# Kernel tuning notes

Hardware: AMD Instinct MI355X
Metric: run time of the kernel (lower is better)

Reference implementation:

```python
import math
import jax, jax.numpy as jnp
from jax import lax

D_MODEL = 1024
BATCH = 4
SEQ = 8192
DEPTH = 2

GRID_W = 64
CTX_LEN = 256
Q_BLOCK = 128
ROPE_BASE = 10000.0
LN_EPS = 1e-6
RMS_EPS = 1e-6
DN_ALPHA = (2 * DEPTH) ** 0.25
DN_BETA = (8 * DEPTH) ** -0.25
FOURIER_GROUPS = 4
FOURIER_GROUP_DIM = D_MODEL // 8
FOURIER_WIDTH = FOURIER_GROUPS * FOURIER_GROUP_DIM
MLA_HEADS = 8
MLA_Q_LORA = D_MODEL // 4
MLA_KV_LORA = D_MODEL // 4
MLA_NOPE = 64
MLA_ROPE = 32
MLA_V = 64
MLA_SCALE = (MLA_NOPE + MLA_ROPE) ** -0.5
MLA_IN_WIDTH = FOURIER_WIDTH + MLA_Q_LORA + MLA_KV_LORA + MLA_ROPE
DIFF_HEADS = 8
DIFF_HEAD_DIM = 64
DIFF_QK_WIDTH = DIFF_HEADS * 2 * DIFF_HEAD_DIM
DIFF_V_WIDTH = DIFF_HEADS * 2 * DIFF_HEAD_DIM
DIFF_SCALE = DIFF_HEAD_DIM ** -0.5
FF_HIDDEN = int(math.ceil(8 * D_MODEL / 3 / 256)) * 256


def layer_norm(x, g=None, b=None):
    xf = x.astype(jnp.float32)
    mu = jnp.mean(xf, axis=-1, keepdims=True)
    var = jnp.mean(jnp.square(xf - mu), axis=-1, keepdims=True)
    y = (xf - mu) * lax.rsqrt(var + LN_EPS)
    if g is not None:
        y = y * g.astype(jnp.float32) + b.astype(jnp.float32)
    return y.astype(x.dtype)


def rms_norm(x, g):
    xf = x.astype(jnp.float32)
    y = xf * lax.rsqrt(jnp.mean(jnp.square(xf), axis=-1, keepdims=True) + RMS_EPS) * g.astype(jnp.float32)
    return y.astype(x.dtype)


def axial_rope(x, rows, cols):
    quarter = x.shape[-1] // 4
    inv = 1.0 / (ROPE_BASE ** (jnp.arange(quarter, dtype=jnp.float32) / quarter))
    bshape = (x.shape[1],) + (1,) * (x.ndim - 3) + (quarter,)
    xf = x.astype(jnp.float32)
    outs = []
    for pos, xh in ((rows, xf[..., :2 * quarter]), (cols, xf[..., 2 * quarter:])):
        ang = (pos.astype(jnp.float32)[:, None] * inv).reshape(bshape)
        cos, sin = jnp.cos(ang), jnp.sin(ang)
        x1, x2 = xh[..., :quarter], xh[..., quarter:]
        outs += [x1 * cos - x2 * sin, x1 * sin + x2 * cos]
    return jnp.concatenate(outs, axis=-1).astype(x.dtype)


def to_blocks(a):
    b, s = a.shape[0], a.shape[1]
    return jnp.moveaxis(a.reshape((b, s // Q_BLOCK, Q_BLOCK) + a.shape[2:]), 1, 0)


def from_blocks(o):
    nb, b, blk = o.shape[0], o.shape[1], o.shape[2]
    return jnp.moveaxis(o, 0, 1).reshape((b, nb * blk) + o.shape[3:])


def fourier_mix(u):
    b, n, _ = u.shape
    z = u.astype(jnp.float32).reshape(b, n, FOURIER_GROUPS, FOURIER_GROUP_DIM)
    z = jnp.fft.fft2(z, axes=(1, 3), norm='ortho').real
    return z.reshape(b, n, FOURIER_WIDTH).astype(u.dtype)


def mla_attend(qn, qr, kn, kr, v):
    s = jnp.einsum('bqhd,bkhd->bhqk', qn, kn) + jnp.einsum('bqhr,bkr->bhqk', qr, kr)
    p = jax.nn.softmax(s.astype(jnp.float32) * MLA_SCALE, axis=-1).astype(v.dtype)
    return jnp.einsum('bhqk,bkhd->bqhd', p, v)


def diff_attend(q, k, v, lam):
    s = jnp.einsum('bqhcd,bkhcd->bhcqk', q, k).astype(jnp.float32) * DIFF_SCALE
    p = jax.nn.softmax(s, axis=-1)
    a = (p[:, :, 0] - lam * p[:, :, 1]).astype(v.dtype)
    return jnp.einsum('bhqk,bkhe->bqhe', a, v)


def swiglu(h, w_gate, w_up, w_down):
    return (jax.nn.silu(h @ w_gate) * (h @ w_up)) @ w_down


def mixer_fourier_mla(h, hc, rows, cols, w_in, q_norm, w_uq, kv_norm, w_ukv, w_out, need_ctx):
    def project(z):
        b, n, _ = z.shape
        u = z @ w_in
        o1 = FOURIER_WIDTH
        o2 = o1 + MLA_Q_LORA
        o3 = o2 + MLA_KV_LORA
        f, cq, ckv, kr = u[..., :o1], u[..., o1:o2], u[..., o2:o3], u[..., o3:]
        q = (rms_norm(cq, q_norm) @ w_uq).reshape(b, n, MLA_HEADS, MLA_NOPE + MLA_ROPE)
        kv = (rms_norm(ckv, kv_norm) @ w_ukv).reshape(b, n, MLA_HEADS, MLA_NOPE + MLA_V)
        return f, q[..., :MLA_NOPE], q[..., MLA_NOPE:], kv[..., :MLA_NOPE], kv[..., MLA_NOPE:], kr

    b, s, _ = h.shape
    f, qn, qr, kn, v, kr = project(h)
    qr = axial_rope(qr, rows, cols)
    kr = axial_rope(kr, rows, cols)
    fc, qnc, qrc, knc, vc, krc = project(hc)
    kn_all = jnp.concatenate([knc, kn], axis=1)
    kr_all = jnp.concatenate([krc, kr], axis=1)
    v_all = jnp.concatenate([vc, v], axis=1)
    att = from_blocks(lax.map(lambda qb: mla_attend(qb[0], qb[1], kn_all, kr_all, v_all),
                              (to_blocks(qn), to_blocks(qr))))
    y = jnp.concatenate([fourier_mix(f), att.reshape(b, s, MLA_HEADS * MLA_V)], axis=-1) @ w_out
    yc = None
    if need_ctx:
        attc = mla_attend(qnc, qrc, knc, krc, vc)
        yc = jnp.concatenate([fourier_mix(fc), attc.reshape(b, hc.shape[1], MLA_HEADS * MLA_V)], axis=-1) @ w_out
    return y, yc


def mixer_diff(h, hc, rows, cols, w_in, lambda_q1, lambda_k1, lambda_q2, lambda_k2, subln, w_out,
               lambda_init, need_ctx):
    def project(z):
        b, n, _ = z.shape
        u = z @ w_in
        q = u[..., :DIFF_QK_WIDTH].reshape(b, n, DIFF_HEADS, 2, DIFF_HEAD_DIM)
        k = u[..., DIFF_QK_WIDTH:2 * DIFF_QK_WIDTH].reshape(b, n, DIFF_HEADS, 2, DIFF_HEAD_DIM)
        v = u[..., 2 * DIFF_QK_WIDTH:].reshape(b, n, DIFF_HEADS, 2 * DIFF_HEAD_DIM)
        return q, k, v

    def finish(o):
        b, n = o.shape[0], o.shape[1]
        o = rms_norm(o, subln) * (1.0 - lambda_init)
        return o.reshape(b, n, DIFF_V_WIDTH) @ w_out

    f32 = jnp.float32
    lam = (jnp.exp(jnp.sum(lambda_q1.astype(f32) * lambda_k1.astype(f32)))
           - jnp.exp(jnp.sum(lambda_q2.astype(f32) * lambda_k2.astype(f32))) + lambda_init)
    q, k, v = project(h)
    q = axial_rope(q, rows, cols)
    k = axial_rope(k, rows, cols)
    qc, kc, vc = project(hc)
    k_all = jnp.concatenate([kc, k], axis=1)
    v_all = jnp.concatenate([vc, v], axis=1)
    att = from_blocks(lax.map(lambda qb: diff_attend(qb, k_all, v_all, lam), to_blocks(q)))
    y = finish(att)
    yc = finish(diff_attend(qc, kc, vc, lam)) if need_ctx else None
    return y, yc


def setup_inputs(seed: int = 0) -> dict:
    key = jax.random.key(seed)
    ks = iter(jax.random.split(key, 48))

    def nrm(shape, scale):
        return jax.random.normal(next(ks), shape, jnp.float32) * scale

    def gain(n):
        return 1.0 + nrm((n,), 0.02)

    d = D_MODEL
    inp = {}
    inp['x'] = nrm((BATCH, SEQ, d), 1.0)
    inp['c'] = nrm((BATCH, d), 1.0)
    inp['ctx'] = nrm((BATCH, CTX_LEN, d), 1.0)
    inp['c_ctx'] = nrm((d,), 1.0)
    inp['l0_w_mod'] = nrm((d, 6 * d), 0.5 * d ** -0.5)
    inp['l0_b_mod'] = nrm((6 * d,), 0.02)
    inp['l0_w_in'] = nrm((d, MLA_IN_WIDTH), d ** -0.5)
    inp['l0_q_norm'] = gain(MLA_Q_LORA)
    inp['l0_w_uq'] = nrm((MLA_Q_LORA, MLA_HEADS * (MLA_NOPE + MLA_ROPE)), MLA_Q_LORA ** -0.5)
    inp['l0_kv_norm'] = gain(MLA_KV_LORA)
    inp['l0_w_ukv'] = nrm((MLA_KV_LORA, MLA_HEADS * (MLA_NOPE + MLA_V)), MLA_KV_LORA ** -0.5)
    inp['l0_w_out'] = nrm((FOURIER_WIDTH + MLA_HEADS * MLA_V, d), DN_BETA * (FOURIER_WIDTH + MLA_HEADS * MLA_V) ** -0.5)
    inp['l0_ln1_g'] = gain(d)
    inp['l0_ln1_b'] = nrm((d,), 0.02)
    inp['l0_w_gate'] = nrm((d, FF_HIDDEN), d ** -0.5)
    inp['l0_w_up'] = nrm((d, FF_HIDDEN), d ** -0.5)
    inp['l0_w_down'] = nrm((FF_HIDDEN, d), DN_BETA * FF_HIDDEN ** -0.5)
    inp['l0_ln2_g'] = gain(d)
    inp['l0_ln2_b'] = nrm((d,), 0.02)
    inp['l1_w_mod'] = nrm((d, 6 * d), 0.5 * d ** -0.5)
    inp['l1_b_mod'] = nrm((6 * d,), 0.02)
    inp['l1_w_in'] = nrm((d, 2 * DIFF_QK_WIDTH + DIFF_V_WIDTH), d ** -0.5)
    inp['l1_lambda_q1'] = nrm((DIFF_HEAD_DIM,), 0.1)
    inp['l1_lambda_k1'] = nrm((DIFF_HEAD_DIM,), 0.1)
    inp['l1_lambda_q2'] = nrm((DIFF_HEAD_DIM,), 0.1)
    inp['l1_lambda_k2'] = nrm((DIFF_HEAD_DIM,), 0.1)
    inp['l1_subln'] = gain(2 * DIFF_HEAD_DIM)
    inp['l1_w_out'] = nrm((DIFF_V_WIDTH, d), DN_BETA * DIFF_V_WIDTH ** -0.5)
    inp['l1_ln1_g'] = gain(d)
    inp['l1_ln1_b'] = nrm((d,), 0.02)
    inp['l1_w_gate'] = nrm((d, FF_HIDDEN), d ** -0.5)
    inp['l1_w_up'] = nrm((d, FF_HIDDEN), d ** -0.5)
    inp['l1_w_down'] = nrm((FF_HIDDEN, d), DN_BETA * FF_HIDDEN ** -0.5)
    inp['l1_ln2_g'] = gain(d)
    inp['l1_ln2_b'] = nrm((d,), 0.02)
    return inp


def reference(x, c, ctx, c_ctx,
              l0_w_mod, l0_b_mod, l0_w_in, l0_q_norm, l0_w_uq, l0_kv_norm, l0_w_ukv, l0_w_out,
              l0_ln1_g, l0_ln1_b, l0_w_gate, l0_w_up, l0_w_down, l0_ln2_g, l0_ln2_b,
              l1_w_mod, l1_b_mod, l1_w_in, l1_lambda_q1, l1_lambda_k1, l1_lambda_q2, l1_lambda_k2,
              l1_subln, l1_w_out, l1_ln1_g, l1_ln1_b, l1_w_gate, l1_w_up, l1_w_down, l1_ln2_g, l1_ln2_b):
    s = x.shape[1]
    ROWS = s // GRID_W
    rows = jnp.repeat(jnp.arange(ROWS, dtype=jnp.int32), GRID_W)
    cols = jnp.tile(jnp.arange(GRID_W, dtype=jnp.int32), ROWS)

    layers = [
        dict(w_mod=l0_w_mod, b_mod=l0_b_mod, ln1_g=l0_ln1_g, ln1_b=l0_ln1_b, w_gate=l0_w_gate,
             w_up=l0_w_up, w_down=l0_w_down, ln2_g=l0_ln2_g, ln2_b=l0_ln2_b,
             mix=(l0_w_in, l0_q_norm, l0_w_uq, l0_kv_norm, l0_w_ukv, l0_w_out)),
        dict(w_mod=l1_w_mod, b_mod=l1_b_mod, ln1_g=l1_ln1_g, ln1_b=l1_ln1_b, w_gate=l1_w_gate,
             w_up=l1_w_up, w_down=l1_w_down, ln2_g=l1_ln2_g, ln2_b=l1_ln2_b,
             mix=(l1_w_in, l1_lambda_q1, l1_lambda_k1, l1_lambda_q2, l1_lambda_k2, l1_subln, l1_w_out)),
    ]

    xc = ctx
    for i in range(DEPTH):
        p = layers[i]
        need_ctx = i < DEPTH - 1
        sh1, sc1, g1, sh2, sc2, g2 = jnp.split(jax.nn.silu(c)[:, None, :] @ p['w_mod'] + p['b_mod'], 6, axis=-1)
        csh1, csc1, cg1, csh2, csc2, cg2 = jnp.split(jax.nn.silu(c_ctx) @ p['w_mod'] + p['b_mod'], 6, axis=-1)
        h = layer_norm(x) * (1.0 + sc1) + sh1
        hc = layer_norm(xc) * (1.0 + csc1) + csh1
        if i % 2 == 0:
            y, yc = mixer_fourier_mla(h, hc, rows, cols, *p['mix'], need_ctx)
        else:
            lambda_init = 0.8 - 0.6 * math.exp(-0.3 * i)
            y, yc = mixer_diff(h, hc, rows, cols, *p['mix'], lambda_init, need_ctx)
        x = layer_norm(DN_ALPHA * x + g1 * y, p['ln1_g'], p['ln1_b'])
        h = layer_norm(x) * (1.0 + sc2) + sh2
        x = layer_norm(DN_ALPHA * x + g2 * swiglu(h, p['w_gate'], p['w_up'], p['w_down']), p['ln2_g'], p['ln2_b'])
        if need_ctx:
            xc = layer_norm(DN_ALPHA * xc + cg1 * yc, p['ln1_g'], p['ln1_b'])
# ... rest of the reference not shown
```

## Files before the change

### kernel.hip

```cpp
#include <hip/hip_runtime.h>
#include <hip/hip_cooperative_groups.h>
#include <cstdio>
#include <cstdint>
namespace cg = cooperative_groups;

#ifndef MK_MULTI
#define MK_MULTI 0
#endif

#define DI __device__ __forceinline__
#define LAS __attribute__((address_space(3)))
typedef unsigned short bf16_t;
typedef short bf16x8 __attribute__((ext_vector_type(8)));
typedef float f32x4 __attribute__((ext_vector_type(4)));
typedef float f32x2 __attribute__((ext_vector_type(2)));
typedef float f32x16 __attribute__((ext_vector_type(16)));
typedef unsigned u32x4 __attribute__((ext_vector_type(4)));
typedef unsigned u32x2 __attribute__((ext_vector_type(2)));
typedef __bf16 bf16x2_t __attribute__((ext_vector_type(2)));

constexpr int DM = 1024, NB = 4, SEQ = 8192, CTX = 256, TPB = SEQ + CTX  , ROWS = NB * TPB  , FF = 2816;
constexpr int NRT = ROWS / 256;
constexpr float LN_EPS = 1e-6f, RMS_EPS = 1e-6f;
constexpr float DN_ALPHA = 1.41421356237f;
// ... 194 lines not shown
    for (;;) {
        const bool has_next = S.next(ui + 1, nxt);
        const char* nA = has_next ? (const char*)g.A + ((size_t)nxt.pb * g.a_bs) * 2 + (size_t)nxt.pm * tstepA : cA;
        const char* nB = has_next ? (const char*)g.Bt + ((size_t)nxt.pb * g.b_bs) * 2 + (size_t)nxt.pn * tstepB : cB;
        for (int t = 0; t < nt; t += 2) {
            const bool last = (t == nt - 2);
            const char* a1 = cA + OFFA(t + 1);
            const char* a2 = last ? nA : cA + OFFA(t + 2); const char* b2 = last ? nB : cB + OFFB(t + 2);
            const char* a3 = last ? nA + OFFA(1) : cA + OFFA(t + 3); const char* b3 = last ? nB + OFFB(1) : cB + OFFB(t + 3);
            PG8_LDB(B0, 0, 0); PG8_LDB(B1, 0, 1); PG8_SCHED; PG8_LDA(At, 0, 0); PG8_STAGE(PG8_SA(1, 1), a1 + hstepA, voffA);
            PG8_WAIT_V(8); PG8_WAIT_L(0); PG8_BAR; PG8_MMA(0, 0, At, B0); PG8_MMA(0, 1, At, B1); PG8_BAR; PG8_SCHED;
            PG8_LDA(At, 0, 1); PG8_STAGE(PG8_SB(0, 0), b2, voffB); PG8_STAGE(PG8_SB(0, 1), b2 + hstepB, voffB); PG8_STAGE(PG8_SA(0, 0), a2, voffA);
            PG8_WAIT_V(8); PG8_WAIT_L(0); PG8_BAR; PG8_MMA(1, 0, At, B0); PG8_MMA(1, 1, At, B1); PG8_BAR; PG8_SCHED;
            PG8_LDB(B0, 1, 0); PG8_LDB(B1, 1, 1); PG8_SCHED; PG8_LDA(At, 1, 0); PG8_STAGE(PG8_SA(0, 1), a2 + hstepA, voffA);
            PG8_WAIT_V(8); PG8_WAIT_L(0); PG8_BAR; PG8_MMA(0, 0, At, B0); PG8_MMA(0, 1, At, B1); PG8_BAR; PG8_SCHED;
            PG8_LDA(At, 1, 1); PG8_STAGE(PG8_SB(1, 0), b3, voffB); PG8_STAGE(PG8_SB(1, 1), b3 + hstepB, voffB); PG8_STAGE(PG8_SA(1, 0), a3, voffA);
            PG8_WAIT_V(8); PG8_WAIT_L(0); PG8_BAR; PG8_MMA(1, 0, At, B0); PG8_MMA(1, 1, At, B1); PG8_BAR; PG8_SCHED;
        }
        if (wr == 0) PG8_BAR;
        E(acc, cur, wr, wc, fr, fq);
        if (!has_next) break;
#pragma unroll
        for (int a = 0; a < 2; ++a)
#pragma unroll
            for (int b = 0; b < 2; ++b)
#pragma unroll
                for (int m = 0; m < 4; ++m)
#pragma unroll
                    for (int n = 0; n < 2; ++n) acc[a][b][m][n] = (f32x4){0.f, 0.f, 0.f, 0.f};
        cur = nxt; cA = nA; cB = nB; ++ui;
        if (wr == 1) PG8_BAR;
    }
    PG8_WAIT_V(0);
    PG8_BAR;
#undef OFFA
#undef OFFB
#undef PG8_SA
#undef PG8_SB
#undef PG8_STAGE
#undef PG8_LDA
#undef PG8_LDB
#undef PG8_MMA
#undef PG8_WAIT_V
#undef PG8_WAIT_L
#undef PG8_BAR
#undef PG8_SCHED
}
}

#define MFMA32(a, b, c) __builtin_amdgcn_mfma_f32_32x32x16_bf16((a), (b), (c), 0, 0, 0)
template <int D1, int D2, int DV>
DI void attn_core(f32x16 (&o)[DV / 32], float& l_out, LAS unsigned char* lds, const bf16_t* q1, const bf16_t* q2,
                  const bf16_t* k1, long ldk1, const bf16_t* k2, long ldk2, const bf16_t* vt, long ldv, int ntiles) {
    constexpr int DQK = D1 + D2, KROW = DQK * 2 + 16, VROW = 144, KT = 64 * KROW, VT = DV * VROW, BUF = KT + VT;
    constexpr int KCH = DQK / 8, NKC = 64 * KCH, NVC = DV * 8, KPT = (NKC + 511) / 512, VPT = NVC / 512;
    const int tid = otid(), lane = tid & 63, r = lane & 31, h = lane >> 5;
    bf16x8 qf[DQK / 16];
#pragma unroll
    for (int d0 = 0; d0 < DQK / 16; ++d0) qf[d0] = (16 * d0 < D1) ? *(const bf16x8*)(q1 + 16 * d0 + 8 * h) : *(const bf16x8*)(q2 + (16 * d0 - D1) + 8 * h);
    u32x4 kreg[KPT], vreg[VPT];
    auto gload = [&](int t) {
#pragma unroll
        for (int i = 0; i < KPT; ++i) { const int c = tid + i * 512; if (c < NKC) { const int row = c / KCH, cc = (c % KCH) * 8;
            kreg[i] = (cc < D1) ? *(const u32x4*)(k1 + (size_t)(t * 64 + row) * ldk1 + cc) : *(const u32x4*)(k2 + (size_t)(t * 64 + row) * ldk2 + (cc - D1)); } }
#pragma unroll
        for (int i = 0; i < VPT; ++i) { const int c = tid + i * 512; const int d = c >> 3, cc = (c & 7) * 8; vreg[i] = *(const u32x4*)(vt + (size_t)d * ldv + t * 64 + cc); }
    };
    auto sstore = [&](int b) {
        LAS unsigned char* kb = lds + b * BUF; LAS unsigned char* vb = kb + KT;
#pragma unroll
        for (int i = 0; i < KPT; ++i) { const int c = tid + i * 512; if (c < NKC) { const int row = c / KCH, cc = (c % KCH) * 8; *(LAS u32x4*)(kb + row * KROW + cc * 2) = kreg[i]; } }
#pragma unroll
        for (int i = 0; i < VPT; ++i) { const int c = tid + i * 512; const int d = c >> 3, cc = (c & 7) * 8; *(LAS u32x4*)(vb + d * VROW + cc * 2) = vreg[i]; }
    };
    const int pr = (r & ~12) | ((r & 4) << 1) | ((r & 8) >> 1);
    float mrun = 0.f, lrun = 0.f;
    f32x16 negm;
#pragma unroll
    for (int i = 0; i < 16; ++i) negm[i] = 0.f;
#pragma unroll
    for (int b = 0; b < DV / 32; ++b)
#pragma unroll
        for (int i = 0; i < 16; ++i) o[b][i] = 0.f;
    gload(0); sstore(0); __syncthreads();
    for (int t = 0; t < ntiles; ++t) {
        if (t + 1 < ntiles) gload(t + 1);
        const LAS unsigned char* kb = lds + (t & 1) * BUF; const LAS unsigned char* vb = kb + KT;
        f32x16 p[2];
        {
            bf16x8 kf[2][DQK / 16];
#pragma unroll
            for (int hf = 0; hf < 2; ++hf)
#pragma unroll
                for (int d0 = 0; d0 < DQK / 16; ++d0) kf[hf][d0] = *(const LAS bf16x8*)(kb + (32 * hf + pr) * KROW + (16 * d0 + 8 * h) * 2);
            __builtin_amdgcn_sched_barrier(0);
#pragma unroll
            for (int d0 = 0; d0 < DQK / 16; ++d0)
#pragma unroll
                for (int hf = 0; hf < 2; ++hf) p[hf] = MFMA32(kf[hf][d0], qf[d0], d0 == 0 ? negm : p[hf]);
            __builtin_amdgcn_sched_barrier(0);
        }
        bf16x8 vf[DV / 32][4];
#define LDV(b) do { _Pragma("unroll") for (int i = 0; i < 4; ++i) vf[b][i] = *(const LAS bf16x8*)(vb + (32 * (b) + r) * VROW + (16 * i + 8 * h) * 2); } while (0)
        LDV(0);
        __builtin_amdgcn_sched_barrier(0);
        float ta = fmaxf(fmaxf(p[0][0], p[0][1]), p[1][0]), tb = fmaxf(fmaxf(p[0][2], p[0][3]), p[1][1]);
        ta = fmaxf(fmaxf(ta, p[1][2]), p[1][3]);
#pragma unroll
        for (int i = 4; i < 16; i += 4) { ta = fmaxf(fmaxf(ta, p[0][i]), p[0][i + 1]); tb = fmaxf(fmaxf(tb, p[0][i + 2]), p[0][i + 3]); ta = fmaxf(fmaxf(ta, p[1][i]), p[1][i + 1]); tb = fmaxf(fmaxf(tb, p[1][i + 2]), p[1][i + 3]); }
        float tm = fmaxf(ta, tb); tm = fmaxf(tm, __shfl_xor(tm, 32));
        if (__any(t == 0 || tm > 8.0f)) {
            const float dl = (t == 0 || tm > 0.f) ? tm : 0.f; mrun += dl;
            const float alpha = __builtin_amdgcn_exp2f(-dl); lrun *= alpha;
#pragma unroll
            for (int i = 0; i < 16; ++i) { p[0][i] -= dl; p[1][i] -= dl; negm[i] = -mrun; }
#pragma unroll
            for (int b = 0; b < DV / 32; ++b)
#pragma unroll
                for (int i = 0; i < 16; ++i) o[b][i] *= alpha;
        }
        float rs0 = 0.f, rs1 = 0.f;
#pragma unroll
        for (int i = 0; i < 16; ++i) { p[0][i] = __builtin_amdgcn_exp2f(p[0][i]); rs0 += p[0][i]; p[1][i] = __builtin_amdgcn_exp2f(p[1][i]); rs1 += p[1][i]; }
        lrun += rs0 + rs1;
        bf16x8 pf[4];
#pragma unroll
        for (int ks = 0; ks < 4; ++ks) { const int hf = ks >> 1, s8 = (ks & 1) * 8; u32x4 w;
            w.x = cvtpk(p[hf][s8 + 0], p[hf][s8 + 1]); w.y = cvtpk(p[hf][s8 + 2], p[hf][s8 + 3]); w.z = cvtpk(p[hf][s8 + 4], p[hf][s8 + 5]); w.w = cvtpk(p[hf][s8 + 6], p[hf][s8 + 7]);
            pf[ks] = __builtin_bit_cast(bf16x8, w); }
        __builtin_amdgcn_sched_barrier(0);
#pragma unroll
        for (int b = 0; b < DV / 32; ++b) {
            if (b + 1 < DV / 32) LDV(b + 1);
            __builtin_amdgcn_sched_barrier(0);
#pragma unroll
            for (int i = 0; i < 4; ++i) o[b] = MFMA32(vf[b][i], pf[i], o[b]);
            __builtin_amdgcn_sched_barrier(0);
        }
#undef LDV
        if (t + 1 < ntiles) sstore((t + 1) & 1);
        __syncthreads();
    }
    l_out = lrun + __shfl_xor(lrun, 32);
}
constexpr int ATTN_LDS = 2 * (64 * (96 * 2 + 16) + 128 * 144);


#define XB_TMO      128
#define XB_XCNT(j)  (256  + 64 * (j))
#define XB_XSUB(j)  (1280 + 64 * (j))
#define XB_XGEN(j)  (2304 + 64 * (j))
#define XB_TOP      3328
#define XB_TOPGEN   3392
#define XCD_BAR_WORDS 3456
#define XB_SPIN_CAP (1u << 18)
DI unsigned xb_ld(unsigned* p)              { return __hip_atomic_load(p, __ATOMIC_RELAXED, __HIP_MEMORY_SCOPE_AGENT); }
DI unsigned xb_add(unsigned* p, unsigned v) { return __hip_atomic_fetch_add(p, v, __ATOMIC_RELAXED, __HIP_MEMORY_SCOPE_AGENT); }
DI unsigned xb_xcc_id() { return (unsigned)__builtin_amdgcn_s_getreg((3 << 11) | 20) & 0xFu; }
#define XB_SPIN(cond, bar) do { unsigned _sp = 0; while (cond) { __builtin_amdgcn_s_sleep(1); \
    if ((++_sp & 255u) == 0u) { if (xb_ld(&(bar)[XB_TMO])) break; if (_sp > XB_SPIN_CAP) { atomicAdd(&(bar)[XB_TMO], 1u); break; } } } } while (0)
struct XcdBarrier { unsigned* bar; unsigned x; volatile LAS unsigned* st; };
DI XcdBarrier xcd_barrier_post(unsigned* bar, volatile LAS unsigned* st) {
    XcdBarrier b; b.bar = bar; b.x = xb_xcc_id(); b.st = st;
    if (threadIdx.x == 0) (void)xb_add(&bar[XB_XCNT(b.x)], 1u);
    return b;
}
DI void xcd_barrier_complete(unsigned* bar, unsigned x, unsigned& nloc, unsigned& nx) {
    const unsigned G = gridDim.x * gridDim.y * gridDim.z;
    unsigned sum, cnt, mine, sp = 0u;
    for (;;) {
        sum = 0u; cnt = 0u; mine = 0u;
#pragma unroll
        for (unsigned j = 0; j < 16; ++j) { const unsigned c = xb_ld(&bar[XB_XCNT(j)]); sum += c; cnt += (c > 0u) ? 1u : 0u; mine = (j == x) ? c : mine; }
        if (sum == G) break;
        __builtin_amdgcn_s_sleep(1);
        if ((++sp & 255u) == 0u) { if (xb_ld(&bar[XB_TMO])) break; if (sp > XB_SPIN_CAP) { atomicAdd(&bar[XB_TMO], 1u); break; } }
    }
    nloc = mine > 0u ? mine : 1u; nx = cnt > 0u ? cnt : 1u;
}
DI void xcd_barrier(const XcdBarrier& b) {
    asm volatile("s_waitcnt vmcnt(0)" ::: "memory");
    __syncthreads();
    if (threadIdx.x == 0) {
        unsigned* bar = b.bar;
        __builtin_amdgcn_s_waitcnt(0);
        unsigned nloc = b.st[0], nx = b.st[1];
        if (nloc == 0u) { xcd_barrier_complete(bar, b.x, nloc, nx); b.st[0] = nloc; b.st[1] = nx; }
        const unsigned old = xb_add(&bar[XB_XSUB(b.x)], 1u);
        const unsigned gen = old / nloc;
        if (old + 1u == (gen + 1u) * nloc) {
            __builtin_amdgcn_fence(__ATOMIC_RELEASE, "agent");
            asm volatile("s_waitcnt vmcnt(0)" ::: "memory");
            const unsigned og = xb_add(&bar[XB_TOP], 1u);
            const unsigned tg = og / nx;
            if (og + 1u == (tg + 1u) * nx) xb_add(&bar[XB_TOPGEN], 1u);
            else XB_SPIN(xb_ld(&bar[XB_TOPGEN]) == tg, bar);
            __builtin_amdgcn_fence(__ATOMIC_ACQUIRE, "agent");
            xb_add(&bar[XB_XGEN(b.x)], 1u);
            asm volatile("s_waitcnt vmcnt(0)" ::: "memory");
        } else {
            XB_SPIN(xb_ld(&bar[XB_XGEN(b.x)]) == gen, bar);
            __builtin_amdgcn_fence(__ATOMIC_ACQUIRE, "agent");
            asm volatile("s_waitcnt vmcnt(0)" ::: "memory");
        }
    }
    __syncthreads();
}

struct Args {
    const float* in[35]; float* out; unsigned char* ws; int ph_lo, ph_hi;
};
enum { I_X = 0, I_C, I_CTX, I_CCTX,
       I0_WMOD, I0_BMOD, I0_WIN, I0_QN, I0_WUQ, I0_KVN, I0_WUKV, I0_WOUT, I0_LN1G, I0_LN1B, I0_WG, I0_WU, I0_WD, I0_LN2G, I0_LN2B,
       I1_WMOD, I1_BMOD, I1_WIN, I1_LQ1, I1_LK1, I1_LQ2, I1_LK2, I1_SUBLN, I1_WOUT, I1_LN1G, I1_LN1B, I1_WG, I1_WU, I1_WD, I1_LN2G, I1_LN2B };

DI bf16_t* tr_dst(int job, int n, unsigned char* ws) {
    switch (job) {
    case 0: return (bf16_t*)(ws + W_IN0) + (size_t)n * 1024;
    case 1: { const int hd = n / 96, d = n % 96; int row; if (d < 64) row = hd * 64 + d; else { const int e = d - 64, t = e >> 3, f = e & 7; row = 512 + hd * 32 + 16 * (t & 1) + 8 * (t >> 1) + f; }
              return (bf16_t*)(ws + W_UQ) + (size_t)row * 256; }
    case 2: { const int hd = n >> 7, d = n & 127; return d < 64 ? (bf16_t*)(ws + W_KN) + (size_t)(hd * 64 + d) * 256 : (bf16_t*)(ws + W_V0) + (size_t)(hd * 64 + d - 64) * 256; }
    case 3: return (bf16_t*)(ws + W_OUT0) + (size_t)n * 1024;
    case 4: return (bf16_t*)(ws + W_GU0) + (size_t)(256 * (n >> 7) + (n & 127)) * 1024;
    case 5: return (bf16_t*)(ws + W_GU0) + (size_t)(256 * (n >> 7) + 128 + (n & 127)) * 1024;
// ... 104 lines not shown
        const float* gate = P.mod + (size_t)cls * 6144 + P.gate_off;
#pragma unroll
        for (int jj = 0; jj < 4; ++jj) { const int c0 = 4 * lane + 256 * jj; const u32x2 yw = *(const u32x2*)(P.Y + (size_t)m * DM + c0); const f32x4 g = *(const f32x4*)(gate + c0);
            v[jj][0] = DN_ALPHA * v[jj][0] + g[0] * bflo(yw.x); v[jj][1] = DN_ALPHA * v[jj][1] + g[1] * bfhi(yw.x);
            v[jj][2] = DN_ALPHA * v[jj][2] + g[2] * bflo(yw.y); v[jj][3] = DN_ALPHA * v[jj][3] + g[3] * bfhi(yw.y); }
        float mean, rstd; ln_stats(v, mean, rstd);
#pragma unroll
        for (int jj = 0; jj < 4; ++jj) { const int c0 = 4 * lane + 256 * jj; const f32x4 g = *(const f32x4*)(P.lng + c0), bb = *(const f32x4*)(P.lnb + c0); v[jj] = (v[jj] - mean) * rstd * g + bb; }
        if (xd) {
#pragma unroll
            for (int jj = 0; jj < 4; ++jj) *(f32x4*)(xd + xoff + 4 * lane + 256 * jj) = v[jj];
        }
    }
    if (P.H) {
        float mean, rstd; ln_stats(v, mean, rstd);
        const float* sc = P.mod2 + (size_t)cls * 6144 + P.sc_off; const float* sh = P.mod2 + (size_t)cls * 6144 + P.sh_off;
#pragma unroll
        for (int jj = 0; jj < 4; ++jj) { const int c0 = 4 * lane + 256 * jj; const f32x4 s1 = *(const f32x4*)(sc + c0), s0 = *(const f32x4*)(sh + c0);
            const f32x4 hh = (v[jj] - mean) * rstd * (s1 + 1.0f) + s0; u32x2 w; w.x = cvtpk(hh[0], hh[1]); w.y = cvtpk(hh[2], hh[3]);
            *(u32x2*)(P.H + (size_t)m * DM + c0) = w; }
    }
}
DI void p3_row(const Args& a, int m, int lane) {
    unsigned char* ws = a.ws; const bf16_t* U = (const bf16_t*)(ws + WS_R3) + (size_t)m * 1280;
    const u32x2 qw = *(const u32x2*)(U + 512 + 4 * lane), kw = *(const u32x2*)(U + 768 + 4 * lane);
    float q[4] = {bflo(qw.x), bfhi(qw.x), bflo(qw.y), bfhi(qw.y)}, k[4] = {bflo(kw.x), bfhi(kw.x), bflo(kw.y), bfhi(kw.y)};
    const float qs = wave_sum(q[0] * q[0] + q[1] * q[1] + q[2] * q[2] + q[3] * q[3]), ks = wave_sum(k[0] * k[0] + k[1] * k[1] + k[2] * k[2] + k[3] * k[3]);
    const float qr = 1.0f / sqrtf(qs * (1.0f / 256.0f) + RMS_EPS), kr_ = 1.0f / sqrtf(ks * (1.0f / 256.0f) + RMS_EPS);
    const f32x4 qg = *(const f32x4*)(a.in[I0_QN] + 4 * lane), kg = *(const f32x4*)(a.in[I0_KVN] + 4 * lane);
    u32x2 w; w.x = cvtpk(q[0] * qr * qg[0], q[1] * qr * qg[1]); w.y = cvtpk(q[2] * qr * qg[2], q[3] * qr * qg[3]);
    *(u32x2*)((bf16_t*)(ws + WS_CQN) + (size_t)m * 256 + 4 * lane) = w;
    w.x = cvtpk(k[0] * kr_ * kg[0], k[1] * kr_ * kg[1]); w.y = cvtpk(k[2] * kr_ * kg[2], k[3] * kr_ * kg[3]);
    *(u32x2*)((bf16_t*)(ws + WS_CKVN) + (size_t)m * 256 + 4 * lane) = w;
    const int d = lane & 31, t = d >> 3, f = d & 7; const float val = bf2f(U[1024 + d]); const float par = __shfl_xor(val, 8);
    const int j = m % TPB, tt = j - CTX; float outv = val;
    if (tt >= 0) { const int pos = (t < 2) ? (tt >> 6) : (tt & 63); const f32x2 cs = ((const f32x2*)(ws + WS_TAB8))[pos * 8 + f];
        outv = (t & 1) ? (par * cs[1] + val * cs[0]) : (val * cs[0] - par * cs[1]); }
    if (lane < 32) ((bf16_t*)(ws + WS_KR))[(size_t)m * 32 + 16 * (t & 1) + 8 * (t >> 1) + f] = (bf16_t)(cvtpk(outv, 0.f) & 0xffffu);
}
DI void mirror_items(const Args& a, int gw, int NGW, int lane) {
    unsigned char* ws = a.ws; bf16_t* MIX = (bf16_t*)(ws + WS_R3); const bf16_t* At = (const bf16_t*)(ws + WS_R2);
    for (int it = gw; it < NB * 512; it += NGW) { const int b = it >> 9, ch = it & 511; const bf16_t* src = At + (size_t)ch * ROWS + b * TPB + CTX; float s = 0.f;
        for (int i = 0; i < 16; ++i) { const u32x4 w = *(const u32x4*)(src + (i * 64 + lane) * 8);
            s += (bflo(w.x) - bfhi(w.x)) + (bflo(w.y) - bfhi(w.y)) + (bflo(w.z) - bfhi(w.z)) + (bflo(w.w) - bfhi(w.w)); }
        s = wave_sum(s) * 0.011048543456039806f;
        if (lane == 0) MIX[(size_t)(b * TPB + CTX + 4096) * DM + ch] = (bf16_t)(cvtpk(s, 0.f) & 0xffffu); }
    const bf16_t* PS = (const bf16_t*)(ws + WS_PS);
    for (int it = gw; it < NB * 4096; it += NGW) { const int b = it >> 12, k = it & 4095;
        bf16_t* src = MIX + (size_t)(b * TPB + CTX + k) * DM + 8 * lane; const u32x4 pc = *(const u32x4*)src; const u32x4 ps = *(const u32x4*)(PS + ((size_t)(b * 4096 + k)) * 512 + 8 * lane);
        u32x4 sm, df;
        sm.x = cvtpk(bflo(pc.x) + bflo(ps.x), bfhi(pc.x) + bfhi(ps.x)); df.x = cvtpk(bflo(pc.x) - bflo(ps.x), bfhi(pc.x) - bfhi(ps.x));
        sm.y = cvtpk(bflo(pc.y) + bflo(ps.y), bfhi(pc.y) + bfhi(ps.y)); df.y = cvtpk(bflo(pc.y) - bflo(ps.y), bfhi(pc.y) - bfhi(ps.y));
        sm.z = cvtpk(bflo(pc.z) + bflo(ps.z), bfhi(pc.z) + bfhi(ps.z)); df.z = cvtpk(bflo(pc.z) - bflo(ps.z), bfhi(pc.z) - bfhi(ps.z));
        sm.w = cvtpk(bflo(pc.w) + bflo(ps.w), bfhi(pc.w) + bfhi(ps.w)); df.w = cvtpk(bflo(pc.w) - bflo(ps.w), bfhi(pc.w) - bfhi(ps.w));
        *(u32x4*)src = sm;
        if (k >= 1) *(u32x4*)(MIX + (size_t)(b * TPB + CTX + 8192 - k) * DM + 8 * lane) = df; }
}

DI bool attn_unit_map(int L, int nunits_big, int& bh, int& qb) {
    if (L < nunits_big) { const int i = L >> 8, c = L & 255; bh = 4 * (c & 7) + i; qb = 1 + (c >> 3); return true; }
    bh = L - nunits_big; qb = 0; return bh < 32;
}
DI void attn_mla_unit(const Args& a, LAS unsigned char* lds, int bh, int qb) {
    unsigned char* ws = a.ws; const int tid = otid(), lane = tid & 63, wave = tid >> 6, r = lane & 31, h = lane >> 5;
    const int b = bh >> 3, hd = bh & 7; const int m = b * TPB + qb * 256 + wave * 32 + r;
    const bf16_t* Q = (const bf16_t*)(ws + WS_Q) + (size_t)m * 768;
    const bf16_t* KN = (const bf16_t*)(ws + WS_KN) + (size_t)(b * TPB) * 512 + hd * 64;
    const bf16_t* KR = (const bf16_t*)(ws + WS_KR) + (size_t)(b * TPB) * 32;
    const bf16_t* VT = (const bf16_t*)(ws + WS_VT0) + (size_t)(hd * 64) * ROWS + b * TPB;
    f32x16 o[2]; float l;
    attn_core<64, 32, 64>(o, l, lds, Q + hd * 64, Q + 512 + hd * 32, KN, 512, KR, 32, VT, ROWS, qb == 0 ? CTX / 64 : TPB / 64);
    const float il = 1.0f / l; bf16_t* dst = (bf16_t*)(ws + WS_R3) + (size_t)m * DM + 512 + hd * 64;
#pragma unroll
    for (int blk = 0; blk < 2; ++blk)
#pragma unroll
        for (int g = 0; g < 4; ++g) { u32x2 w; w.x = cvtpk(o[blk][4 * g] * il, o[blk][4 * g + 1] * il); w.y = cvtpk(o[blk][4 * g + 2] * il, o[blk][4 * g + 3] * il);
            *(u32x2*)(dst + 32 * blk + 8 * g + 4 * h) = w; }
}
DI void attn_diff_unit(const Args& a, LAS unsigned char* lds, int bh, int qb, float lam) {
    unsigned char* ws = a.ws; const int tid = otid(), lane = tid & 63, wave = tid >> 6, r = lane & 31, h = lane >> 5;
    const int b = bh >> 3, hd = bh & 7; const int m = b * TPB + qb * 256 + wave * 32 + r;
    const bf16_t* QK = (const bf16_t*)(ws + WS_R3);
    const bf16_t* VT = (const bf16_t*)(ws + WS_VT1) + (size_t)(hd * 128) * ROWS + b * TPB;
    LAS unsigned* stash = (LAS unsigned*)(lds + 55296) + wave * 2048 + lane;
    f32x16 o[4]; float l;
    {
        const bf16_t* q = QK + (size_t)m * 2048 + (hd * 2) * 64; const bf16_t* k = QK + (size_t)(b * TPB) * 2048 + 1024 + (hd * 2) * 64;
        attn_core<64, 0, 128>(o, l, lds, q, q, k, 2048, k, 2048, VT, ROWS, TPB / 64);
        const float il = 1.0f / l;
#pragma unroll
        for (int blk = 0; blk < 4; ++blk)
#pragma unroll
            for (int i = 0; i < 8; ++i) stash[(blk * 8 + i) * 64] = cvtpk(o[blk][2 * i] * il, o[blk][2 * i + 1] * il);
    }
    {
        const bf16_t* q = QK + (size_t)m * 2048 + (hd * 2 + 1) * 64; const bf16_t* k = QK + (size_t)(b * TPB) * 2048 + 1024 + (hd * 2 + 1) * 64;
        attn_core<64, 0, 128>(o, l, lds, q, q, k, 2048, k, 2048, VT, ROWS, TPB / 64);
    }
    const float il = lam / l; float ss = 0.f;
#pragma unroll
    for (int blk = 0; blk < 4; ++blk)
#pragma unroll
        for (int i = 0; i < 8; ++i) { const unsigned aw = stash[(blk * 8 + i) * 64]; const float x0 = bflo(aw) - o[blk][2 * i] * il, x1 = bfhi(aw) - o[blk][2 * i + 1] * il; o[blk][2 * i] = x0; o[blk][2 * i + 1] = x1; ss += x0 * x0 + x1 * x1; }
    ss += __shfl_xor(ss, 32);
    const float rn = (1.0f - LAMBDA_INIT) / sqrtf(ss * (1.0f / 128.0f) + RMS_EPS);
    const float* sub = a.in[I1_SUBLN]; bf16_t* dst = (bf16_t*)(ws + WS_R2) + (size_t)m * DM + hd * 128;
#pragma unroll
    for (int blk = 0; blk < 4; ++blk)
#pragma unroll
        for (int g = 0; g < 4; ++g) { const int d0 = 32 * blk + 8 * g + 4 * h; const f32x4 sg = *(const f32x4*)(sub + d0);
            u32x2 w; w.x = cvtpk(o[blk][4 * g] * rn * sg[0], o[blk][4 * g + 1] * rn * sg[1]); w.y = cvtpk(o[blk][4 * g + 2] * rn * sg[2], o[blk][4 * g + 3] * rn * sg[3]);
            *(u32x2*)(dst + d0) = w; }
}

constexpr int NPHASES = 18;
constexpr int LDS_BYTES = 147456;
struct GOp { int kind; pg8::Gemm g; bf16_t* O; int ldc, o_bs, ai_extra; float scale; int q_tiles, rope_from; };

DI bool get_gemm(int ph, int sub, const Args& a, GOp& op) {
    unsigned char* ws = a.ws;
    bf16_t* R2 = (bf16_t*)(ws + WS_R2); bf16_t* R3 = (bf16_t*)(ws + WS_R3);
    op.kind = 0; op.o_bs = 0; op.ai_extra = 0; op.scale = 1.0f; op.q_tiles = 0; op.rope_from = 0;
    pg8::Gemm& g = op.g; g.nB = 1; g.a_bs = 0; g.b_bs = 0; g.rot = 0; g.a_seg = 0; g.b_seg = 0; g.skipctx = 0;
#define SETK(k_) do { g.K = (k_); g.kseg = (k_) / 64; g.a_seg = (k_); g.b_seg = (k_); } while (0)
    switch (ph * 8 + sub) {
    case 2 * 8 + 0:
        g.A = R2; g.a_rs = 1024; g.nM = NRT; g.Bt = (const bf16_t*)(ws + W_IN0); g.b_rs = 1024; g.nN = 5; SETK(1024); op.O = R3; op.ldc = 1280; return true;
    case 3 * 8 + 0:
        g.A = (const bf16_t*)(ws + W_DC); g.a_rs = 128; g.nM = 1; g.Bt = R3; g.b_rs = 1280; g.nN = NRT; g.nB = 4; g.b_bs = 128; SETK(128);
        op.O = R2; op.ldc = ROWS; op.o_bs = 128 * ROWS; op.ai_extra = 384 * ROWS; return true;
    case 4 * 8 + 0:
        op.kind = 1; g.A = (const bf16_t*)(ws + WS_CQN); g.a_rs = 256; g.nM = NRT; g.Bt = (const bf16_t*)(ws + W_UQ); g.b_rs = 256; g.nN = 3; SETK(256);
        op.O = (bf16_t*)(ws + WS_Q); op.ldc = 768; op.scale = MLA_QSCALE; op.q_tiles = 3; op.rope_from = 2; return true;
    case 4 * 8 + 1:
        g.A = (const bf16_t*)(ws + WS_CKVN); g.a_rs = 256; g.nM = NRT; g.Bt = (const bf16_t*)(ws + W_KN); g.b_rs = 256; g.nN = 2; SETK(256); g.rot = 140;
        op.O = (bf16_t*)(ws + WS_KN); op.ldc = 512; return true;
    case 4 * 8 + 2:
        g.A = (const bf16_t*)(ws + W_V0); g.a_rs = 256; g.nM = 2; g.Bt = (const bf16_t*)(ws + WS_CKVN); g.b_rs = 256; g.nN = NRT; SETK(256); g.rot = 148;
        op.O = (bf16_t*)(ws + WS_VT0); op.ldc = ROWS; return true;
    case 4 * 8 + 3:
        g.A = (const bf16_t*)(ws + WS_DN); g.a_rs = 16384; g.nM = 16; g.Bt = R2 + CTX; g.b_rs = ROWS; g.nN = 2; g.nB = 4; g.b_bs = TPB; SETK(8192); g.rot = 152;
        op.O = R3 + (size_t)CTX * DM; op.ldc = DM; op.o_bs = TPB * DM; return true;
    case 4 * 8 + 4:
        g.A = (const bf16_t*)(ws + WS_DN) + 8192; g.a_rs = 16384; g.nM = 16; g.Bt = R2 + CTX + (size_t)512 * ROWS; g.b_rs = ROWS; g.nN = 2; g.nB = 4; g.b_bs = TPB; SETK(8192); g.rot = 24;
        op.O = (bf16_t*)(ws + WS_PS); op.ldc = 512; op.o_bs = 4096 * 512; return true;
    case 4 * 8 + 5:
        g.A = (const bf16_t*)(ws + W_D256); g.a_rs = 512; g.nM = 1; g.Bt = R2; g.b_rs = ROWS; g.nN = 2; g.nB = 4; g.b_bs = TPB; g.K = 512; g.kseg = 4; g.a_seg = 256; g.b_seg = 512 * ROWS; g.rot = 0;
        op.O = R3; op.ldc = DM; op.o_bs = TPB * DM; return true;
    case 6 * 8 + 0:
        g.A = R3; g.a_rs = 1024; g.nM = NRT; g.Bt = (const bf16_t*)(ws + W_OUT0); g.b_rs = 1024; g.nN = 4; SETK(1024); op.O = (bf16_t*)(ws + WS_Y0); op.ldc = DM; return true;
    case 8 * 8 + 0: case 15 * 8 + 0:
        op.kind = 3; g.A = R2; g.a_rs = 1024; g.nM = (ph == 8 ? NRT : 128); g.skipctx = (ph != 8); g.Bt = (const bf16_t*)(ws + (ph == 8 ? W_GU0 : W_GU1)); g.b_rs = 1024; g.nN = 22; SETK(1024); op.O = R3; op.ldc = FF; return true;
    case 9 * 8 + 0: case 16 * 8 + 0:
        g.A = R3; g.a_rs = FF; g.nM = (ph == 9 ? NRT : 128); g.skipctx = (ph != 9); g.Bt = (const bf16_t*)(ws + (ph == 9 ? W_D0 : W_D1)); g.b_rs = FF; g.nN = 4; SETK(FF); op.O = R2; op.ldc = DM; return true;
    case 11 * 8 + 0:
        op.kind = 2; g.A = R2; g.a_rs = 1024; g.nM = NRT; g.Bt = (const bf16_t*)(ws + W_QK1); g.b_rs = 1024; g.nN = 8; SETK(1024);
        op.O = R3; op.ldc = 2048; op.scale = DIFF_QSCALE; op.q_tiles = 4; op.rope_from = 0; return true;
    case 11 * 8 + 1:
        g.A = (const bf16_t*)(ws + W_V1); g.a_rs = 1024; g.nM = 4; g.Bt = R2; g.b_rs = 1024; g.nN = NRT; SETK(1024); g.rot = 32;
        op.O = (bf16_t*)(ws + WS_VT1); op.ldc = ROWS; return true;
    case 13 * 8 + 0:
        g.A = R2; g.a_rs = 1024; g.nM = 128; g.skipctx = 1; g.Bt = (const bf16_t*)(ws + W_OUT1); g.b_rs = 1024; g.nN = 4; SETK(1024); op.O = R3; op.ldc = DM; return true;
    default: return false;
    }
#undef SETK
}

DI bool get_rowpass(int ph, const Args& a, RowPass& P) {
    unsigned char* ws = a.ws; const float* MOD0 = (const float*)(ws + WS_MOD); const float* MOD1 = MOD0 + 5 * 6144;
    float* XC = (float*)(ws + WS_XC); bf16_t* R2 = (bf16_t*)(ws + WS_R2);
    switch (ph) {
    case 1:  P = RowPass{a.in[I_X], a.in[I_CTX], nullptr, nullptr, nullptr, MOD0, 0, nullptr, nullptr, MOD0, 1024, 0, R2, 0}; return true;
    case 7:  P = RowPass{a.in[I_X], a.in[I_CTX], a.out, XC, (const bf16_t*)(ws + WS_Y0), MOD0, 2048, a.in[I0_LN1G], a.in[I0_LN1B], MOD0, 4096, 3072, R2, 0}; return true;
    case 10: P = RowPass{a.out, XC, a.out, XC, R2, MOD0, 5120, a.in[I0_LN2G], a.in[I0_LN2B], MOD1, 1024, 0, R2, 0}; return true;
    case 14: P = RowPass{a.out, XC, a.out, XC, (const bf16_t*)(ws + WS_R3), MOD1, 2048, a.in[I1_LN1G], a.in[I1_LN1B], MOD1, 4096, 3072, R2, 1}; return true;
    case 17: P = RowPass{a.out, XC, a.out, XC, R2, MOD1, 5120, a.in[I1_LN2G], a.in[I1_LN2B], MOD1, 0, 0, nullptr, 1}; return true;
    default: return false;
    }
}

__global__ void __launch_bounds__(512, 2) fwd_kernel(Args a) {
    extern __shared__ __attribute__((aligned(16))) unsigned char lds_raw[];
    LAS unsigned char* lds = (LAS unsigned char*)lds_raw;
    const int G = gridDim.x;
    volatile LAS unsigned* bst = (volatile LAS unsigned*)(lds + LDS_BYTES - 64);
    if (threadIdx.x < 2) bst[threadIdx.x] = 0u;
    __syncthreads();
    XcdBarrier xbar = xcd_barrier_post((unsigned*)(a.ws + WS_BAR), bst);
    for (int ph = a.ph_lo; ph < a.ph_hi; ++ph) {
// ... 62 lines not shown
```

Before: 5.399 ms.

## Deepen attention K/V pipeline to four LDS buffers and interleave exp with PV MFMAs

The attention core moves from a double-buffered K/V tile loop to four LDS buffers with a prefetch distance of two tiles, and synchronises only every other tile. The softmax exponentials and bf16 packing are now spread between the P·V MFMAs, and the V fragments are loaded per k-slice with ping-pong registers. The aim is to hide global-load, LDS and transcendental latency behind matrix work and to cut barrier count. To free the LDS region the extra buffers need, the differential-attention stash of the first softmax output moves from LDS to the global output buffer, which adds global traffic and raises register pressure.

After: 5.307 ms. Within noise of the previous version (-1.7%).

```diff
diff --git a/kernel.hip b/kernel.hip
--- a/kernel.hip
+++ b/kernel.hip
@@ -300,10 +300,10 @@
     for (int b = 0; b < DV / 32; ++b)
 #pragma unroll
         for (int i = 0; i < 16; ++i) o[b][i] = 0.f;
-    gload(0); sstore(0); __syncthreads();
+    gload(0); sstore(0); if (ntiles > 1) { gload(1); sstore(1); } __syncthreads();
     for (int t = 0; t < ntiles; ++t) {
-        if (t + 1 < ntiles) gload(t + 1);
-        const LAS unsigned char* kb = lds + (t & 1) * BUF; const LAS unsigned char* vb = kb + KT;
+        if (t + 2 < ntiles) gload(t + 2);
+        const LAS unsigned char* kb = lds + (t & 3) * BUF; const LAS unsigned char* vb = kb + KT;
         f32x16 p[2];
         {
             bf16x8 kf[2][DQK / 16];
@@ -318,9 +318,10 @@
                 for (int hf = 0; hf < 2; ++hf) p[hf] = MFMA32(kf[hf][d0], qf[d0], d0 == 0 ? negm : p[hf]);
             __builtin_amdgcn_sched_barrier(0);
         }
-        bf16x8 vf[DV / 32][4];
-#define LDV(b) do { _Pragma("unroll") for (int i = 0; i < 4; ++i) vf[b][i] = *(const LAS bf16x8*)(vb + (32 * (b) + r) * VROW + (16 * i + 8 * h) * 2); } while (0)
-        LDV(0);
+        constexpr int NBLK = DV / 32;
+        bf16x8 vk[2][NBLK];
+#define LDVK(buf, ks) do { _Pragma("unroll") for (int b_ = 0; b_ < NBLK; ++b_) vk[buf][b_] = *(const LAS bf16x8*)(vb + (32 * b_ + r) * VROW + (16 * (ks) + 8 * h) * 2); } while (0)
+        LDVK(0, 0);
         __builtin_amdgcn_sched_barrier(0);
         float ta = fmaxf(fmaxf(p[0][0], p[0][1]), p[1][0]), tb = fmaxf(fmaxf(p[0][2], p[0][3]), p[1][1]);
         ta = fmaxf(fmaxf(ta, p[1][2]), p[1][3]);
@@ -337,27 +338,33 @@
 #pragma unroll
                 for (int i = 0; i < 16; ++i) o[b][i] *= alpha;
         }
-        float rs0 = 0.f, rs1 = 0.f;
-#pragma unroll
-        for (int i = 0; i < 16; ++i) { p[0][i] = __builtin_amdgcn_exp2f(p[0][i]); rs0 += p[0][i]; p[1][i] = __builtin_amdgcn_exp2f(p[1][i]); rs1 += p[1][i]; }
-        lrun += rs0 + rs1;
-        bf16x8 pf[4];
-#pragma unroll
-        for (int ks = 0; ks < 4; ++ks) { const int hf = ks >> 1, s8 = (ks & 1) * 8; u32x4 w;
-            w.x = cvtpk(p[hf][s8 + 0], p[hf][s8 + 1]); w.y = cvtpk(p[hf][s8 + 2], p[hf][s8 + 3]); w.z = cvtpk(p[hf][s8 + 4], p[hf][s8 + 5]); w.w = cvtpk(p[hf][s8 + 6], p[hf][s8 + 7]);
-            pf[ks] = __builtin_bit_cast(bf16x8, w); }
+        bf16x8 pf[4]; float rs = 0.f; u32x4 wq;
+#define EXPPART(ks, j) do { const int hf_ = (ks) >> 1, s8_ = ((ks) & 1) * 8; const float e0_ = __builtin_amdgcn_exp2f(p[hf_][s8_ + 2 * (j)]), e1_ = __builtin_amdgcn_exp2f(p[hf_][s8_ + 2 * (j) + 1]); \
+        rs += e0_; rs += e1_; wq[j] = cvtpk(e0_, e1_); } while (0)
+        EXPPART(0, 0); EXPPART(0, 1); EXPPART(0, 2); EXPPART(0, 3); pf[0] = __builtin_bit_cast(bf16x8, wq);
         __builtin_amdgcn_sched_barrier(0);
 #pragma unroll
-        for (int b = 0; b < DV / 32; ++b) {
-            if (b + 1 < DV / 32) LDV(b + 1);
+        for (int ks = 0; ks < 4; ++ks) {
+            if (ks < 3) LDVK((ks + 1) & 1, ks + 1);
             __builtin_amdgcn_sched_barrier(0);
 #pragma unroll
-            for (int i = 0; i < 4; ++i) o[b] = MFMA32(vf[b][i], pf[i], o[b]);
-            __builtin_amdgcn_sched_barrier(0);
-        }
-#undef LDV
-        if (t + 1 < ntiles) sstore((t + 1) & 1);
-        __syncthreads();
+            for (int b = 0; b < NBLK; ++b) {
+                o[b] = MFMA32(vk[ks & 1][b], pf[ks], o[b]);
+                if (ks < 3) {
+#pragma unroll
+                    for (int j = b * (4 / NBLK); j < (b + 1) * (4 / NBLK); ++j) {
+                        if (ks == 0) EXPPART(1, j); else if (ks == 1) EXPPART(2, j); else EXPPART(3, j);
+                    }
+                }
+                __builtin_amdgcn_sched_barrier(0);
+            }
+            if (ks < 3) pf[ks + 1] = __builtin_bit_cast(bf16x8, wq);
+        }
+        lrun += rs;
+#undef LDVK
+#undef EXPPART
+        if (t + 2 < ntiles) sstore((t + 2) & 3);
+        if (t & 1) __syncthreads();
     }
     l_out = lrun + __shfl_xor(lrun, 32);
 }
@@ -628,7 +635,7 @@
     const int b = bh >> 3, hd = bh & 7; const int m = b * TPB + qb * 256 + wave * 32 + r;
     const bf16_t* QK = (const bf16_t*)(ws + WS_R3);
     const bf16_t* VT = (const bf16_t*)(ws + WS_VT1) + (size_t)(hd * 128) * ROWS + b * TPB;
-    LAS unsigned* stash = (LAS unsigned*)(lds + 55296) + wave * 2048 + lane;
+    bf16_t* dst = (bf16_t*)(ws + WS_R2) + (size_t)m * DM + hd * 128;
     f32x16 o[4]; float l;
     {
         const bf16_t* q = QK + (size_t)m * 2048 + (hd * 2) * 64; const bf16_t* k = QK + (size_t)(b * TPB) * 2048 + 1024 + (hd * 2) * 64;
@@ -637,7 +644,7 @@
 #pragma unroll
         for (int blk = 0; blk < 4; ++blk)
 #pragma unroll
-            for (int i = 0; i < 8; ++i) stash[(blk * 8 + i) * 64] = cvtpk(o[blk][2 * i] * il, o[blk][2 * i + 1] * il);
+            for (int g = 0; g < 4; ++g) { u32x2 w; w.x = cvtpk(o[blk][4 * g] * il, o[blk][4 * g + 1] * il); w.y = cvtpk(o[blk][4 * g + 2] * il, o[blk][4 * g + 3] * il); *(u32x2*)(dst + 32 * blk + 8 * g + 4 * h) = w; }
     }
     {
         const bf16_t* q = QK + (size_t)m * 2048 + (hd * 2 + 1) * 64; const bf16_t* k = QK + (size_t)(b * TPB) * 2048 + 1024 + (hd * 2 + 1) * 64;
@@ -647,10 +654,12 @@
 #pragma unroll
     for (int blk = 0; blk < 4; ++blk)
 #pragma unroll
-        for (int i = 0; i < 8; ++i) { const unsigned aw = stash[(blk * 8 + i) * 64]; const float x0 = bflo(aw) - o[blk][2 * i] * il, x1 = bfhi(aw) - o[blk][2 * i + 1] * il; o[blk][2 * i] = x0; o[blk][2 * i + 1] = x1; ss += x0 * x0 + x1 * x1; }
+        for (int g = 0; g < 4; ++g) { const u32x2 aw = *(const u32x2*)(dst + 32 * blk + 8 * g + 4 * h);
+            const float x0 = bflo(aw.x) - o[blk][4 * g] * il, x1 = bfhi(aw.x) - o[blk][4 * g + 1] * il, x2 = bflo(aw.y) - o[blk][4 * g + 2] * il, x3 = bfhi(aw.y) - o[blk][4 * g + 3] * il;
+            o[blk][4 * g] = x0; o[blk][4 * g + 1] = x1; o[blk][4 * g + 2] = x2; o[blk][4 * g + 3] = x3; ss += (x0 * x0 + x1 * x1) + (x2 * x2 + x3 * x3); }
     ss += __shfl_xor(ss, 32);
     const float rn = (1.0f - LAMBDA_INIT) / sqrtf(ss * (1.0f / 128.0f) + RMS_EPS);
-    const float* sub = a.in[I1_SUBLN]; bf16_t* dst = (bf16_t*)(ws + WS_R2) + (size_t)m * DM + hd * 128;
+    const float* sub = a.in[I1_SUBLN];
 #pragma unroll
     for (int blk = 0; blk < 4; ++blk)
 #pragma unroll
```
